# Performance work log

Hardware: AMD Instinct MI355X
Metric: run time of the kernel (lower is better)

## Reference

```python
"""Hybrid interleaved decoder trunk: DEPTH layers alternating two token mixers.

Even layers: differential attention (Diff-Transformer) with ALiBi, headwise RMSNorm
and a Mamba-style SiLU gate path. Odd layers: chunked causal spatial-gating MLP
(gMLP SGU over 128-position chunks, 8 channel groups) with a Mamba-style SiLU gate
path. Each layer: x += mixer(rmsnorm(x)); x += sigmoid(x W_g) * (p[i] W_p).
Final RMSNorm.

Inputs: x (BATCH, SEQ, D_MODEL) f32, p (DEPTH, BATCH, SEQ, 256) f32, weights.
Output: (BATCH, SEQ, D_MODEL).
"""
import math
import jax, jax.numpy as jnp
from jax import lax
import numpy as np

D_MODEL = 1024
BATCH = 8
SEQ = 4096
DEPTH = 4

N_MIXERS = 2
ATTN_HEADS = 8
ATTN_HEAD_DIM = D_MODEL // (2 * ATTN_HEADS)
ATTN_V_DIM = 2 * ATTN_HEAD_DIM
ATTN_WIDTH = ATTN_HEADS * ATTN_V_DIM
ATTN_IN = 4 * ATTN_WIDTH
Q_BLOCK = 128
LAMBDA_STD = 0.1
SGU_EXPAND = 2
SGU_WIDTH = SGU_EXPAND * D_MODEL
SGU_GROUPS = 8
SGU_GROUP_DIM = SGU_WIDTH // SGU_GROUPS
SGU_IN = 3 * SGU_WIDTH
CHUNK = 128
PLE_DIM = 256

N_ATTN_LAYERS = (DEPTH + 1) // 2
N_SGU_LAYERS = DEPTH // 2
NORM_EPS = 1e-6
SUBLN_EPS = 1e-5
LN_EPS = 1e-5


def rms_norm(x, g, eps=NORM_EPS):
    xf = x.astype(jnp.float32)
    y = xf * lax.rsqrt(jnp.mean(xf * xf, axis=-1, keepdims=True) + eps)
    return (y * g.astype(jnp.float32)).astype(x.dtype)


def layer_norm(x, g, b, eps=LN_EPS):
    xf = x.astype(jnp.float32)
    mu = jnp.mean(xf, axis=-1, keepdims=True)
    xc = xf - mu
    var = jnp.mean(xc * xc, axis=-1, keepdims=True)
    y = xc * lax.rsqrt(var + eps) * g.astype(jnp.float32) + b.astype(jnp.float32)
    return y.astype(x.dtype)


def alibi_slopes(n_heads):
    return jnp.asarray(2.0 ** (-8.0 * np.arange(1, n_heads + 1) / n_heads), dtype=jnp.float32)


def diff_attention_mixer(h, w_in, lam_q1, lam_k1, lam_q2, lam_k2, subln_g, w_out, lambda_init):
    B, S, _ = h.shape
    H, dh, dv = ATTN_HEADS, ATTN_HEAD_DIM, ATTN_V_DIM
    z = h @ w_in
    q, k, v, gate = jnp.split(z, 4, axis=-1)
    q = q.reshape(B, S, H, 2, dh)
    k = k.reshape(B, S, H, 2, dh)
    q1, q2 = q[..., 0, :], q[..., 1, :]
    k1, k2 = k[..., 0, :], k[..., 1, :]
    v = v.reshape(B, S, H, dv)
    f32 = jnp.float32
    lam = (jnp.exp(jnp.sum(lam_q1.astype(f32) * lam_k1.astype(f32)))
           - jnp.exp(jnp.sum(lam_q2.astype(f32) * lam_k2.astype(f32))) + lambda_init)
    slopes = alibi_slopes(H)
    scale = dh ** -0.5
    key_pos = jnp.arange(S)
    n_blocks = S // Q_BLOCK

    def block(i):
        start = i * Q_BLOCK
        qb1 = lax.dynamic_slice_in_dim(q1, start, Q_BLOCK, axis=1)
        qb2 = lax.dynamic_slice_in_dim(q2, start, Q_BLOCK, axis=1)
        qpos = start + jnp.arange(Q_BLOCK)
        dist = (qpos[:, None] - key_pos[None, :]).astype(f32)
        causal = dist >= 0
        bias = -slopes[:, None, None] * dist[None]

        def probs(qb, kk):
            s = jnp.einsum('bqhd,bkhd->bhqk', qb, kk).astype(f32) * scale + bias
            s = jnp.where(causal, s, -jnp.inf)
            return jax.nn.softmax(s, axis=-1)

        a = probs(qb1, k1) - lam * probs(qb2, k2)
        return jnp.einsum('bhqk,bkhd->bqhd', a.astype(v.dtype), v)

    o = lax.map(block, jnp.arange(n_blocks))
    o = jnp.moveaxis(o, 0, 1).reshape(B, S, H, dv)
    o = rms_norm(o, subln_g, SUBLN_EPS) * (1.0 - lambda_init)
    o = o.reshape(B, S, ATTN_WIDTH) * jax.nn.silu(gate)
    return o @ w_out


def sgu_mixer(h, w_in, ln_g, ln_b, w_s, b_s, w_out):
    B, S, _ = h.shape
    z = h @ w_in
    uv = jax.nn.gelu(z[..., :2 * SGU_WIDTH], approximate=False)
    gate = z[..., 2 * SGU_WIDTH:]
    u, v = jnp.split(uv, 2, axis=-1)
    v = layer_norm(v, ln_g, ln_b)
    v = v.reshape(B, S // CHUNK, CHUNK, SGU_GROUPS, SGU_GROUP_DIM)
    causal = jnp.tril(jnp.ones((CHUNK, CHUNK), dtype=w_s.dtype))
    mixed = (jnp.einsum('gts,bcsgd->bctgd', w_s * causal, v)
             + b_s.T[:, :, None])
    y = u * mixed.reshape(B, S, SGU_WIDTH) * jax.nn.silu(gate)
    return y @ w_out


def setup_inputs(seed: int = 0) -> dict:
    key = jax.random.key(seed)
    ks = jax.random.split(key, 24)
    nrm = jax.random.normal
    D = D_MODEL
    na, ns = N_ATTN_LAYERS, N_SGU_LAYERS
    return {
        "x": nrm(ks[0], (BATCH, SEQ, D), jnp.float32),
        "p": nrm(ks[1], (DEPTH, BATCH, SEQ, PLE_DIM), jnp.float32),
        "attn_norm": 1.0 + 0.02 * nrm(ks[2], (na, D), jnp.float32),
        "attn_w_in": nrm(ks[3], (na, D, ATTN_IN), jnp.float32) * D ** -0.5,
        "attn_lam_q1": LAMBDA_STD * nrm(ks[4], (na, ATTN_HEAD_DIM), jnp.float32),
        "attn_lam_k1": LAMBDA_STD * nrm(ks[5], (na, ATTN_HEAD_DIM), jnp.float32),
        "attn_lam_q2": LAMBDA_STD * nrm(ks[6], (na, ATTN_HEAD_DIM), jnp.float32),
        "attn_lam_k2": LAMBDA_STD * nrm(ks[7], (na, ATTN_HEAD_DIM), jnp.float32),
        "attn_subln": 1.0 + 0.02 * nrm(ks[8], (na, ATTN_V_DIM), jnp.float32),
        "attn_w_out": nrm(ks[9], (na, ATTN_WIDTH, D), jnp.float32) * ATTN_WIDTH ** -0.5,
        "sgu_norm": 1.0 + 0.02 * nrm(ks[10], (ns, D), jnp.float32),
        "sgu_w_in": nrm(ks[11], (ns, D, SGU_IN), jnp.float32) * D ** -0.5,
        "sgu_ln_g": 1.0 + 0.02 * nrm(ks[12], (ns, SGU_WIDTH), jnp.float32),
        "sgu_ln_b": 0.02 * nrm(ks[13], (ns, SGU_WIDTH), jnp.float32),
        "sgu_w_s": nrm(ks[14], (ns, SGU_GROUPS, CHUNK, CHUNK), jnp.float32) * CHUNK ** -0.5,
        "sgu_b_s": 1.0 + 0.02 * nrm(ks[15], (ns, SGU_GROUPS, CHUNK), jnp.float32),
        "sgu_w_out": nrm(ks[16], (ns, SGU_WIDTH, D), jnp.float32) * SGU_WIDTH ** -0.5,
        "ple_proj": nrm(ks[17], (DEPTH, PLE_DIM, D), jnp.float32) * PLE_DIM ** -0.5,
        "ple_gate": nrm(ks[18], (DEPTH, D, D), jnp.float32) * D ** -0.5,
        "final_norm": 1.0 + 0.02 * nrm(ks[19], (D,), jnp.float32),
    }


def reference(x, p, attn_norm, attn_w_in, attn_lam_q1, attn_lam_k1, attn_lam_q2, attn_lam_k2,
              attn_subln, attn_w_out, sgu_norm, sgu_w_in, sgu_ln_g, sgu_ln_b, sgu_w_s, sgu_b_s,
              sgu_w_out, ple_proj, ple_gate, final_norm):
    for i in range(DEPTH):
        j = i // N_MIXERS
        if i % N_MIXERS == 0:
            lambda_init = 0.8 - 0.6 * math.exp(-0.3 * i)
            h = rms_norm(x, attn_norm[j])
            x = x + diff_attention_mixer(h, attn_w_in[j], attn_lam_q1[j], attn_lam_k1[j],
                                         attn_lam_q2[j], attn_lam_k2[j], attn_subln[j],
                                         attn_w_out[j], lambda_init)
        else:
            h = rms_norm(x, sgu_norm[j])
            x = x + sgu_mixer(h, sgu_w_in[j], sgu_ln_g[j], sgu_ln_b[j], sgu_w_s[j],
                              sgu_b_s[j], sgu_w_out[j])
        x = x + (p[i] @ ple_proj[i]) * jax.nn.sigmoid(x @ ple_gate[i])
    return rms_norm(x, final_norm)
```

## Files before the change

kernel.hip:

```cpp
#include <hip/hip_runtime.h>
#include <hip/hip_cooperative_groups.h>
#include <cstdio>
#include <cstdint>
namespace cg = cooperative_groups;

#define DI __device__ __forceinline__
typedef unsigned short bf16_t;
typedef short bf16x8 __attribute__((ext_vector_type(8)));
typedef short s16x4 __attribute__((ext_vector_type(4)));
typedef float f32x2 __attribute__((ext_vector_type(2)));
typedef float f32x4 __attribute__((ext_vector_type(4)));
typedef float f32x16 __attribute__((ext_vector_type(16)));
typedef __bf16 bf16x2v __attribute__((ext_vector_type(2)));
typedef unsigned u32x2 __attribute__((ext_vector_type(2)));
typedef unsigned u32x4 __attribute__((ext_vector_type(4)));

constexpr int T_ = 32768, S_ = 4096;
constexpr size_t MiB = 1024 * 1024;
constexpr size_t OFF_XB = 0, OFF_BIG = 64 * MiB, OFF_WIN = 448 * MiB, OFF_WOA = 460 * MiB, OFF_WOS = 464 * MiB, OFF_WP = 472 * MiB,
                 OFF_WG = 474 * MiB, OFF_PB = 482 * MiB, OFF_SS = 498 * MiB, OFF_VST = 500 * MiB, OFF_WSB = 508 * MiB;
constexpr int LDS_BYTES = 128 * 1024;
#define LOG2E 1.4426950408889634f

struct Params {
    const float *x, *p, *attn_norm, *attn_w_in, *lq1, *lk1, *lq2, *lk2, *subln, *attn_w_out, *sgu_norm, *sgu_w_in, *ln_g, *ln_b, *w_s, *b_s,
        *sgu_w_out, *ple_proj, *ple_gate, *final_norm;
    float* out;
    char* ws;
    float lam_init0, lam_init2;
};

DI int otid() { int t = threadIdx.x; asm volatile("" : "+v"(t)); return t; }
DI unsigned pk2(float a, float b) { f32x2 v = {a, b}; return __builtin_bit_cast(unsigned, __builtin_convertvector(v, bf16x2v)); }
DI bf16_t f2bf(float a) { return (bf16_t)(pk2(a, 0.f) & 0xffffu); }
DI float bflo(unsigned u) { return __uint_as_float(u << 16); }
DI float bfhi(unsigned u) { return __uint_as_float(u & 0xffff0000u); }
DI float sigmoidf_(float x) { return __builtin_amdgcn_rcpf(1.f + __builtin_amdgcn_exp2f(-x * LOG2E)); }
DI float siluf_(float x) { return x * sigmoidf_(x); }
DI f32x2 gelu_pk(f32x2 v) {
    const f32x2 av = __builtin_elementwise_abs(v), d = av * 0.2316418882f + 1.0f;
    f32x2 t; t.x = __builtin_amdgcn_rcpf(d.x); t.y = __builtin_amdgcn_rcpf(d.y);
    f32x2 q = t * 0.5307027145f + (-0.7265760135f); q = q * t + 0.7107068705f; q = q * t + (-0.142248368f); q = q * t + 0.127414796f; q = q * t;
    const f32x2 s = (v * v) * (-0.72134752044f);
    f32x2 e; e.x = __builtin_amdgcn_exp2f(s.x); e.y = __builtin_amdgcn_exp2f(s.y);
    const f32x2 m = v * (q * e), r = v - m;
    f32x2 o; o.x = v.x < 0.f ? m.x : r.x; o.y = v.y < 0.f ? m.y : r.y; return o;
}
DI int fxr(int row) { return ((row & 3) << 2) | ((row >> 2) & 3); }

DI void conv_T(const float* src, int K, int N, bf16_t* dst, const float* gain, int nscale, float cs, char* ldsc) {
    float* lds = (float*)ldsc;
    const int tilesN = N / 64, ntile = (K / 64) * tilesN;
    for (int ti = blockIdx.x; ti < ntile; ti += gridDim.x) {
        const int tk = ti / tilesN, tn = ti % tilesN; const int tx = otid();
        __syncthreads();
#pragma unroll
        for (int i = 0; i < 8; ++i) {
            const int e = tx + i * 512, kk = e >> 6, nn = e & 63;
            float v = src[(size_t)(tk * 64 + kk) * N + tn * 64 + nn];
            if (gain) v *= gain[tk * 64 + kk];
            if (tn * 64 + nn < nscale) v *= cs;
            lds[kk * 65 + nn] = v;
        }
        __syncthreads();
#pragma unroll
        for (int i = 0; i < 8; ++i) {
            const int e = tx + i * 512, nn = e >> 6, kk = e & 63;
            dst[(size_t)(tn * 64 + nn) * K + tk * 64 + kk] = f2bf(lds[kk * 65 + nn]);
        }
    }
}
DI void conv_flat(const float* src, bf16_t* dst, size_t n) {
    const size_t nch = n / 8;
    const int tx = otid();
    for (size_t c = (size_t)blockIdx.x * 512 + tx; c < nch; c += (size_t)gridDim.x * 512) {
        const f32x4 a = *(const f32x4*)(src + c * 8), b = *(const f32x4*)(src + c * 8 + 4);
        u32x4 w; w.x = pk2(a[0], a[1]); w.y = pk2(a[2], a[3]); w.z = pk2(b[0], b[1]); w.w = pk2(b[2], b[3]);
        *(u32x4*)(dst + c * 8) = w;
    }
}

typedef __attribute__((address_space(3))) unsigned char lds_uc;
constexpr int HTB = 128 * 64 * 2;
DI int lds_byte(int r, int c) { const int st = (r >> 4) * 2 + (c >> 5), rr = r & 15, cc = c & 31, ob = rr * 64 + cc * 2; return st * 1024 + (ob ^ (((ob >> 9) & 1) << 5)); }
DI void stage_rc(int b, int& R, int& C) { const int st = b / 1024, sb = b % 1024, swz = sb ^ (((sb >> 9) & 1) << 5); R = (st >> 1) * 16 + swz / 64; C = (st & 1) * 32 + (swz % 64) / 2; }
struct Unit { int pm, pn; };
struct StaticOrder {
    int nM, nN, nwg, G, c;
    DI void init(int M, int N, int G_, int c_) { nM = M / 256; nN = N / 256; nwg = nM * nN; G = G_; c = c_; }
    DI bool next(int i, Unit& u) const {
        const long L = (long)i * G + c; if (L >= nwg) return false;
        int wgid = (int)L; { const int q = nwg / 8, r = nwg % 8, xcd = wgid % 8, off = wgid / 8; wgid = (xcd < r ? xcd * (q + 1) : r * (q + 1) + (xcd - r) * q) + off; }
        const int nig = 8 * nN, gid = wgid / nig, fm = gid * 8, gsz = (nM - fm) < 8 ? (nM - fm) : 8;
        u.pm = fm + ((wgid % nig) % gsz); u.pn = (wgid % nig) / gsz; return true;
    }
};

template <class Epi>
DI void gemm_phase(char* lds_generic, const bf16_t* A, int lda, const bf16_t* Bt, int ldb, int K, int M, int N, const Epi& E) {
    lds_uc* lds = (lds_uc*)lds_generic;
    const int tid = otid(), wid = __builtin_amdgcn_readfirstlane(tid >> 6), lane = tid & 63, wr = wid >> 2, wc = wid & 3, fr = lane & 15, fq = lane >> 4;
    StaticOrder S; S.init(M, N, gridDim.x, blockIdx.x);
    const int nt = K / 64;
    unsigned voffA[2], voffB[2];
// ... 88 lines not shown
DI float quad_sum(float v) { v += __shfl_xor(v, 16); v += __shfl_xor(v, 32); return v; }

struct EpiQKVG {
    bf16_t* out; const float* ss;
    DI void operator()(EPI_ARGS) const {
#pragma unroll
        for (int ai = 0; ai < 2; ++ai)
#pragma unroll
            for (int m = 0; m < 4; ++m) { const int row = ROW_OF(ai, m); const float rs = rs_from_ss(ss, row);
#pragma unroll
                for (int bj = 0; bj < 2; ++bj)
#pragma unroll
                    for (int n = 0; n < 2; ++n) st_bf4(out + (size_t)row * 4096 + COL_OF(bj, n), acc[ai][bj][m][n] * rs); }
    }
};
struct EpiSguIn {
    bf16_t* z; const float* ss; float* vst;
    DI void operator()(EPI_ARGS) const {
        const bool do_gelu = pn < 16, do_stats = (pn >= 8) && (pn < 16);
#pragma unroll
        for (int ai = 0; ai < 2; ++ai)
#pragma unroll
            for (int m = 0; m < 4; ++m) { const int row = ROW_OF(ai, m); const float rs = rs_from_ss(ss, row); float s1 = 0.f, s2 = 0.f;
#pragma unroll
                for (int bj = 0; bj < 2; ++bj)
#pragma unroll
                    for (int n = 0; n < 2; ++n) { f32x4 v = acc[ai][bj][m][n] * rs;
                        if (do_gelu) { const f32x2 a = gelu_pk((f32x2){v[0], v[1]}), b = gelu_pk((f32x2){v[2], v[3]}); v = (f32x4){a.x, a.y, b.x, b.y}; }
                        s1 += (v[0] + v[1]) + (v[2] + v[3]); s2 += (v[0] * v[0] + v[1] * v[1]) + (v[2] * v[2] + v[3] * v[3]);
                        st_bf4(z + (size_t)row * 6144 + COL_OF(bj, n), v); }
                if (do_stats) { s1 = quad_sum(s1); s2 = quad_sum(s2);
                    if (fq == 0) *(f32x2*)(vst + ((size_t)row * 32 + (pn - 8) * 4 + wc) * 2) = (f32x2){s1, s2}; } }
    }
};
struct EpiRes {
    const float* xin; float* xr; bf16_t* xb; int ldxb;
    DI void operator()(EPI_ARGS) const {
#pragma unroll
        for (int ai = 0; ai < 2; ++ai)
#pragma unroll
            for (int m = 0; m < 4; ++m) { const int row = ROW_OF(ai, m);
#pragma unroll
                for (int bj = 0; bj < 2; ++bj)
#pragma unroll
                    for (int n = 0; n < 2; ++n) { const int col = COL_OF(bj, n); const f32x4 v = *(const f32x4*)(xin + (size_t)row * 1024 + col) + acc[ai][bj][m][n];
                        *(f32x4*)(xr + (size_t)row * 1024 + col) = v; st_bf4(xb + (size_t)row * ldxb + col, v); } }
    }
};
struct EpiE {
    bf16_t* e; int lde;
    DI void operator()(EPI_ARGS) const {
#pragma unroll
        for (int ai = 0; ai < 2; ++ai)
#pragma unroll
            for (int m = 0; m < 4; ++m) { const int row = ROW_OF(ai, m);
#pragma unroll
                for (int bj = 0; bj < 2; ++bj)
#pragma unroll
                    for (int n = 0; n < 2; ++n) st_bf4(e + (size_t)row * lde + COL_OF(bj, n), acc[ai][bj][m][n]); }
    }
};
struct EpiGate {
    float* xr; const bf16_t* e; int lde; bf16_t* xb; float* ss;
    DI void operator()(EPI_ARGS) const {
#pragma unroll
        for (int ai = 0; ai < 2; ++ai)
#pragma unroll
            for (int m = 0; m < 4; ++m) { const int row = ROW_OF(ai, m); float s2 = 0.f;
#pragma unroll
                for (int bj = 0; bj < 2; ++bj)
#pragma unroll
                    for (int n = 0; n < 2; ++n) { const int col = COL_OF(bj, n);
                        const f32x4 xm = *(const f32x4*)(xr + (size_t)row * 1024 + col); const u32x2 ew = *(const u32x2*)(e + (size_t)row * lde + col);
                        const f32x4 g = acc[ai][bj][m][n]; f32x4 v;
                        v[0] = xm[0] + bflo(ew.x) * sigmoidf_(g[0]); v[1] = xm[1] + bfhi(ew.x) * sigmoidf_(g[1]);
                        v[2] = xm[2] + bflo(ew.y) * sigmoidf_(g[2]); v[3] = xm[3] + bfhi(ew.y) * sigmoidf_(g[3]);
                        s2 += (v[0] * v[0] + v[1] * v[1]) + (v[2] * v[2] + v[3] * v[3]);
                        *(f32x4*)(xr + (size_t)row * 1024 + col) = v; st_bf4(xb + (size_t)row * 1024 + col, v); }
                s2 = quad_sum(s2);
                if (fq == 0) ss[(size_t)row * 16 + pn * 4 + wc] = s2; }
    }
};

DI void attn_unit(bf16_t* big, int b, int h, int qb, float lam, float slope2, const float* subln_g, float oscale, char* lds) {
    int tid_ = threadIdx.x; asm volatile("" : "+v"(tid_));
    const int tid = tid_, wid = tid >> 6, lane = tid & 63, w = wid & 3, j = wid >> 2, hf = lane >> 5, l32 = lane & 31;
    const int q0 = qb * 128;
    const size_t rowbase = (size_t)b * S_;
    const float NEG_INF = -__builtin_inff();
    bf16x8 qf[4];
    { const bf16_t* Qp = big + (rowbase + q0 + 32 * w + l32) * 4096 + h * 128 + j * 64;
#pragma unroll
      for (int ks = 0; ks < 4; ++ks) qf[ks] = *(const bf16x8*)(Qp + 16 * ks + 8 * hf); }
    f32x16 o[4];
#pragma unroll
    for (int mo = 0; mo < 4; ++mo)
#pragma unroll
        for (int r = 0; r < 16; ++r) o[mo][r] = 0.f;
    float m_run = NEG_INF, l_run = 0.f;
    const int nkt = 2 * qb + 2;
    const bf16_t* Kg = big + rowbase * 4096 + 1024 + h * 128;
    const bf16_t* Vg = big + rowbase * 4096 + 2048 + h * 128;
    u32x4 rg[4];
    auto load_tile = [&](int kt) {
        const size_t key = (size_t)kt * 64 + (tid >> 3);
        rg[0] = *(const u32x4*)(Kg + key * 4096 + (tid & 7) * 8);
        rg[1] = *(const u32x4*)(Kg + key * 4096 + 64 + (tid & 7) * 8);
#pragma unroll
        for (int i = 0; i < 2; ++i) { const int c = tid + 512 * i; const size_t k2 = (size_t)kt * 64 + (c >> 4); rg[2 + i] = *(const u32x4*)(Vg + k2 * 4096 + (c & 15) * 8); }
    };
    auto store_tile = [&](char* buf) {
        { const int row = tid >> 3, ch = tid & 7; const int o_ = row * 128 + ((ch ^ (row & 7)) << 4);
          *(u32x4*)(buf + o_) = rg[0]; *(u32x4*)(buf + 8192 + o_) = rg[1]; }
#pragma unroll
        for (int i = 0; i < 2; ++i) { const int c = tid + 512 * i, row = c >> 4, ch = c & 15; *(u32x4*)(buf + 16384 + row * 256 + ((ch ^ fxr(row)) << 4)) = rg[2 + i]; }
    };
    __syncthreads();
    load_tile(nkt - 1);
    store_tile(lds);
    __syncthreads();
    const int g_blk = (lane >> 4) & 1, g_q = (lane & 15) >> 2, g_p = lane & 3;
    int it = 0;
    for (int kt = nkt - 1; kt >= 0; --kt, ++it) {
        char* buf = lds + (it & 1) * 32768;
        char* nbuf = lds + ((it + 1) & 1) * 32768;
        if (kt > 0) load_tile(kt - 1);
        const bool skip = (64 * kt > q0 + 32 * w + 31);
        if (!skip) {
            const char* kb = buf + j * 8192; const char* vb = buf + 16384;
            f32x16 st[2];
#pragma unroll
            for (int mt = 0; mt < 2; ++mt) {
#pragma unroll
                for (int r = 0; r < 16; ++r) st[mt][r] = 0.f;
#pragma unroll
                for (int ks = 0; ks < 4; ++ks) { const int row = 32 * mt + l32, ch = 2 * ks + hf;
                    const bf16x8 kf = *(const bf16x8*)(kb + row * 128 + ((ch ^ (row & 7)) << 4));
                    st[mt] = __builtin_amdgcn_mfma_f32_32x32x16_bf16(kf, qf[ks], st[mt], 0, 0, 0); }
            }
            __builtin_amdgcn_sched_barrier(0);
            const float kbias = slope2 * (float)(64 * kt - q0 + 4 * hf);
            const bool diag = (64 * kt + 63 > q0 + 32 * w);
            const int qrel = q0 + 32 * w + l32 - 64 * kt - 4 * hf;
            float tm = NEG_INF;
#pragma unroll
            for (int mt = 0; mt < 2; ++mt)
#pragma unroll
                for (int r = 0; r < 16; ++r) { const int ko = 32 * mt + (r & 3) + 8 * (r >> 2);
                    float s = st[mt][r] + (kbias + slope2 * (float)ko);
                    if (diag && ko > qrel) s = NEG_INF;
                    st[mt][r] = s; tm = fmaxf(tm, s); }
            tm = fmaxf(tm, __shfl_xor(tm, 32));
            const float mn = fmaxf(m_run, tm);
            const float alpha = __builtin_amdgcn_exp2f(m_run - mn);
            m_run = mn;
            float ps = 0.f;
#pragma unroll
            for (int mt = 0; mt < 2; ++mt)
#pragma unroll
                for (int r = 0; r < 16; ++r) { const float p = __builtin_amdgcn_exp2f(st[mt][r] - mn); st[mt][r] = p; ps += p; }
            l_run = l_run * alpha + ps;
            if (__any(alpha != 1.f)) {
#pragma unroll
                for (int mo = 0; mo < 4; ++mo)
#pragma unroll
                    for (int r = 0; r < 16; ++r) o[mo][r] *= alpha;
            }
            __builtin_amdgcn_sched_barrier(0);
            bf16x8 pf[4];
#pragma unroll
            for (int kk = 0; kk < 4; ++kk) { const int mt = kk >> 1, s8 = (kk & 1) * 8; u32x4 pw;
                pw.x = pk2(st[mt][s8 + 0], st[mt][s8 + 1]); pw.y = pk2(st[mt][s8 + 2], st[mt][s8 + 3]);
                pw.z = pk2(st[mt][s8 + 4], st[mt][s8 + 5]); pw.w = pk2(st[mt][s8 + 6], st[mt][s8 + 7]);
                pf[kk] = __builtin_bit_cast(bf16x8, pw); }
            __builtin_amdgcn_sched_barrier(0);
#pragma unroll
            for (int mo = 0; mo < 4; ++mo)
#pragma unroll
                for (int kk = 0; kk < 4; ++kk) {
                    const int row0 = 16 * kk + 4 * hf + g_q, row1 = row0 + 8, ch = 4 * mo + 2 * g_blk + (g_p >> 1);
                    const s16x4 lo = __builtin_amdgcn_ds_read_tr16_b64_v4i16((__attribute__((address_space(3))) s16x4*)(vb + row0 * 256 + ((ch ^ fxr(row0)) << 4) + 8 * (g_p & 1)));
                    const s16x4 hi = __builtin_amdgcn_ds_read_tr16_b64_v4i16((__attribute__((address_space(3))) s16x4*)(vb + row1 * 256 + ((ch ^ fxr(row1)) << 4) + 8 * (g_p & 1)));
                    const bf16x8 vf = {lo[0], lo[1], lo[2], lo[3], hi[0], hi[1], hi[2], hi[3]};
                    o[mo] = __builtin_amdgcn_mfma_f32_32x32x16_bf16(vf, pf[kk], o[mo], 0, 0, 0);
                    if (kk == 3) __builtin_amdgcn_sched_barrier(0);
                }
        }
        if (kt > 0) store_tile(nbuf);
        __syncthreads();
    }
    const float l_tot = l_run + __shfl_xor(l_run, 32);
    float inv = 1.f / l_tot; if (j == 1) inv *= lam;
    float* ex = (float*)lds;
    if (j == 1) {
#pragma unroll
        for (int mo = 0; mo < 4; ++mo)
#pragma unroll
            for (int r = 0; r < 16; ++r) ex[(w * 64 + mo * 16 + r) * 64 + lane] = o[mo][r] * inv;
    }
    __syncthreads();
    if (j == 0) {
        float sq = 0.f;
#pragma unroll
        for (int mo = 0; mo < 4; ++mo)
#pragma unroll
            for (int r = 0; r < 16; ++r) { const float v = o[mo][r] * inv - ex[(w * 64 + mo * 16 + r) * 64 + lane]; o[mo][r] = v; sq += v * v; }
        sq += __shfl_xor(sq, 32);
        const float rn = rsqrtf(sq * (1.f / 128.f) + 1e-5f) * oscale;
        bf16_t* rowp = big + (rowbase + q0 + 32 * w + l32) * 4096 + h * 128;
#pragma unroll
        for (int mo = 0; mo < 4; ++mo)
#pragma unroll
            for (int rq = 0; rq < 4; ++rq) { const int dv = 32 * mo + 8 * rq + 4 * hf;
                const u32x2 gw = *(const u32x2*)(rowp + 3072 + dv); const f32x4 sg = *(const f32x4*)(subln_g + dv);
                f32x4 v;
                v[0] = o[mo][4 * rq + 0] * rn * sg[0] * siluf_(bflo(gw.x)); v[1] = o[mo][4 * rq + 1] * rn * sg[1] * siluf_(bfhi(gw.x));
                v[2] = o[mo][4 * rq + 2] * rn * sg[2] * siluf_(bflo(gw.y)); v[3] = o[mo][4 * rq + 3] * rn * sg[3] * siluf_(bfhi(gw.y));
                st_bf4(rowp + dv, v); }
    }
}

DI void sgu_unit(bf16_t* z, int chunk, int g, const bf16_t* wsb, const float* bs, const float* lng, const float* lnb, const float* vst, char* lds) {
    int tid_ = threadIdx.x; asm volatile("" : "+v"(tid_));
    const int tid = tid_, wid = tid >> 6, lane = tid & 63, tt = wid & 3, dh = wid >> 2, hf = lane >> 5, l32 = lane & 31;
    const int t0 = chunk * 128;
    float* stt = (float*)(lds + 65536);
    __syncthreads();
    if (tid < 128) { const f32x4* pv = (const f32x4*)(vst + (size_t)(t0 + tid) * 64); float s1 = 0.f, s2 = 0.f;
#pragma unroll
        for (int i = 0; i < 16; ++i) { const f32x4 q4 = pv[i]; s1 += q4[0] + q4[2]; s2 += q4[1] + q4[3]; }
        const float mu = s1 * (1.f / 2048.f), var = s2 * (1.f / 2048.f) - mu * mu;
        stt[2 * tid] = mu; stt[2 * tid + 1] = rsqrtf(fmaxf(var, 0.f) + 1e-5f); }
    const int nks = 2 * (tt + 1);
    bf16x8 wf[8];
#pragma unroll
    for (int ks = 0; ks < 8; ++ks) { if (ks < nks) wf[ks] = *(const bf16x8*)(wsb + ((size_t)g * 128 + 32 * tt + l32) * 128 + 16 * ks + 8 * hf); else wf[ks] = (bf16x8){0, 0, 0, 0, 0, 0, 0, 0}; }
    const int ch = tid & 31;
    float gq[8], bq[8];
    { const f32x4 a = *(const f32x4*)(lng + g * 256 + ch * 8), b = *(const f32x4*)(lng + g * 256 + ch * 8 + 4), c = *(const f32x4*)(lnb + g * 256 + ch * 8), d = *(const f32x4*)(lnb + g * 256 + ch * 8 + 4);
#pragma unroll
      for (int i = 0; i < 4; ++i) { gq[i] = a[i]; gq[4 + i] = b[i]; bq[i] = c[i]; bq[4 + i] = d[i]; } }
    __syncthreads();
#pragma unroll
    for (int i = 0; i < 8; ++i) { const int row = (tid >> 5) + 16 * i;
        const u32x4 raw = *(const u32x4*)(z + (size_t)(t0 + row) * 6144 + 2048 + g * 256 + ch * 8);
        const float mu = stt[2 * row], rstd = stt[2 * row + 1];
        float f[8]; f[0] = bflo(raw.x); f[1] = bfhi(raw.x); f[2] = bflo(raw.y); f[3] = bfhi(raw.y); f[4] = bflo(raw.z); f[5] = bfhi(raw.z); f[6] = bflo(raw.w); f[7] = bfhi(raw.w);
#pragma unroll
        for (int e = 0; e < 8; ++e) f[e] = (f[e] - mu) * rstd * gq[e] + bq[e];
        u32x4 w4; w4.x = pk2(f[0], f[1]); w4.y = pk2(f[2], f[3]); w4.z = pk2(f[4], f[5]); w4.w = pk2(f[6], f[7]);
        *(u32x4*)(lds + row * 512 + ((ch ^ fxr(row)) << 4)) = w4; }
    __syncthreads();
    f32x16 acc[4];
#pragma unroll
    for (int mo = 0; mo < 4; ++mo)
#pragma unroll
        for (int r = 0; r < 16; ++r) acc[mo][r] = 0.f;
    const int g_blk = (lane >> 4) & 1, g_q = (lane & 15) >> 2, g_p = lane & 3;
#pragma unroll
    for (int ks = 0; ks < 8; ++ks) {
        if (ks < nks) {
#pragma unroll
            for (int mo = 0; mo < 4; ++mo) {
                const int row0 = 16 * ks + 8 * hf + g_q, row1 = row0 + 4, chx = 4 * (dh * 4 + mo) + 2 * g_blk + (g_p >> 1);
                const s16x4 lo = __builtin_amdgcn_ds_read_tr16_b64_v4i16((__attribute__((address_space(3))) s16x4*)(lds + row0 * 512 + ((chx ^ fxr(row0)) << 4) + 8 * (g_p & 1)));
                const s16x4 hi = __builtin_amdgcn_ds_read_tr16_b64_v4i16((__attribute__((address_space(3))) s16x4*)(lds + row1 * 512 + ((chx ^ fxr(row1)) << 4) + 8 * (g_p & 1)));
                const bf16x8 vf = {lo[0], lo[1], lo[2], lo[3], hi[0], hi[1], hi[2], hi[3]};
                acc[mo] = __builtin_amdgcn_mfma_f32_32x32x16_bf16(vf, wf[ks], acc[mo], 0, 0, 0);
            }
        }
    }
    const float bsv = bs[g * 128 + 32 * tt + l32];
    bf16_t* rowp = z + (size_t)(t0 + 32 * tt + l32) * 6144 + g * 256;
#pragma unroll
    for (int mo = 0; mo < 4; ++mo)
#pragma unroll
        for (int rq = 0; rq < 4; ++rq) { const int d = (dh * 4 + mo) * 32 + 8 * rq + 4 * hf;
            const u32x2 uw = *(const u32x2*)(rowp + d), gw = *(const u32x2*)(rowp + 4096 + d);
            f32x4 v;
            v[0] = bflo(uw.x) * (acc[mo][4 * rq + 0] + bsv) * siluf_(bflo(gw.x)); v[1] = bfhi(uw.x) * (acc[mo][4 * rq + 1] + bsv) * siluf_(bfhi(gw.x));
            v[2] = bflo(uw.y) * (acc[mo][4 * rq + 2] + bsv) * siluf_(bflo(gw.y)); v[3] = bfhi(uw.y) * (acc[mo][4 * rq + 3] + bsv) * siluf_(bfhi(gw.y));
            st_bf4(rowp + d, v); }
}

DI float wave_sum(float v) {
#pragma unroll
    for (int o = 32; o > 0; o >>= 1) v += __shfl_xor(v, o);
    return v;
}

__global__ __launch_bounds__(512) void mega_fwd(Params P) {
    extern __shared__ __attribute__((aligned(16))) char lds[];
    cg::grid_group grid = cg::this_grid();
#define WS_PTRS char* ws = P.ws; asm volatile("" : "+s"(ws)); \
    bf16_t* XB = (bf16_t*)(ws + OFF_XB); bf16_t* BIG = (bf16_t*)(ws + OFF_BIG); bf16_t* WIN = (bf16_t*)(ws + OFF_WIN); \
    bf16_t* WOA = (bf16_t*)(ws + OFF_WOA); bf16_t* WOS = (bf16_t*)(ws + OFF_WOS); bf16_t* WP = (bf16_t*)(ws + OFF_WP); bf16_t* WG = (bf16_t*)(ws + OFF_WG); \
    bf16_t* PB = (bf16_t*)(ws + OFF_PB); float* SS = (float*)(ws + OFF_SS); float* VST = (float*)(ws + OFF_VST); bf16_t* WSB = (bf16_t*)(ws + OFF_WSB); \
    (void)XB; (void)BIG; (void)WIN; (void)WOA; (void)WOS; (void)WP; (void)WG; (void)PB; (void)SS; (void)VST; (void)WSB;
    float* XR = P.out;
    const int G = gridDim.x;
    {
    WS_PTRS

    for (int jl = 0; jl < 2; ++jl) {
        conv_T(P.attn_w_out + (size_t)jl * 1024 * 1024, 1024, 1024, WOA + (size_t)jl * 1024 * 1024, nullptr, 0, 1.f, lds);
        conv_T(P.sgu_w_out + (size_t)jl * 2048 * 1024, 2048, 1024, WOS + (size_t)jl * 1024 * 2048, nullptr, 0, 1.f, lds);
    }
    for (int i = 0; i < 4; ++i) {
        conv_T(P.ple_proj + (size_t)i * 256 * 1024, 256, 1024, WP + (size_t)i * 1024 * 256, nullptr, 0, 1.f, lds);
        conv_T(P.ple_gate + (size_t)i * 1024 * 1024, 1024, 1024, WG + (size_t)i * 1024 * 1024, nullptr, 0, 1.f, lds);
    }
    conv_T(P.attn_w_in, 1024, 4096, WIN, P.attn_norm, 1024, 0.125f * LOG2E, lds);
    { const int tid = otid();
    for (size_t e = (size_t)blockIdx.x * 512 + tid; e < (size_t)2 * 8 * 128 * 128; e += (size_t)G * 512) {
        const int s = (int)(e & 127), t = (int)((e >> 7) & 127);
        WSB[e] = (s <= t) ? f2bf(P.w_s[e]) : (bf16_t)0;
    } }
    { const int tid = otid(), wid = tid >> 6, lane = tid & 63;
    for (int row = blockIdx.x * 8 + wid; row < T_; row += G * 8) {
        const float* xr = P.x + (size_t)row * 1024; float sq = 0.f;
#pragma unroll
        for (int i = 0; i < 4; ++i) { const f32x4 v = *(const f32x4*)(xr + i * 256 + lane * 4); sq += (v[0] * v[0] + v[1] * v[1]) + (v[2] * v[2] + v[3] * v[3]);
            st_bf4(XB + (size_t)row * 1024 + i * 256 + lane * 4, v); }
        sq = wave_sum(sq);
        if (lane < 16) SS[(size_t)row * 16 + lane] = (lane == 0) ? sq : 0.f;
    } }
    }
    grid.sync();

#pragma unroll 1
    for (int layer = 0; layer < 4; ++layer) {
        WS_PTRS
        const int jl = layer >> 1;
        const bool is_attn = (layer & 1) == 0;
        const float* xin = (layer == 0) ? P.x : XR;
        conv_flat(P.p + (size_t)layer * T_ * 256, PB, (size_t)T_ * 256);
        if (is_attn) {
            { EpiQKVG epi{BIG, SS}; gemm_phase(lds, XB, 1024, WIN, 1024, 1024, T_, 4096, epi); }
            grid.sync();
            {
                float lam; const int lane = otid() & 63;
                { const float a = (lane < 64) ? P.lq1[jl * 64 + lane] * P.lk1[jl * 64 + lane] : 0.f, b2 = P.lq2[jl * 64 + lane] * P.lk2[jl * 64 + lane];
                  lam = __expf(wave_sum(a)) - __expf(wave_sum(b2)) + (layer == 0 ? P.lam_init0 : P.lam_init2); }
                const float oscale = 1.f - (layer == 0 ? P.lam_init0 : P.lam_init2);
                const int xcd = blockIdx.x & 7, slot = blockIdx.x >> 3;
                if (G == 256) {
                    for (int i = 0; i < 4; ++i) {
                        const int bh = i * 16 + xcd * 2 + (slot >> 4), pq = slot & 15;
                        const int b = bh >> 3, h = bh & 7;
                        const float slope2 = exp2f(-(float)(h + 1)) * LOG2E;
                        attn_unit(BIG, b, h, 31 - pq, lam, slope2, P.subln + jl * 128, oscale, lds);
                        attn_unit(BIG, b, h, pq, lam, slope2, P.subln + jl * 128, oscale, lds);
                    }
                } else {
                    for (int u = blockIdx.x; u < 2048; u += G) {
                        const int bh = u >> 5, qb = 31 - (u & 31); const int b = bh >> 3, h = bh & 7;
                        const float slope2 = exp2f(-(float)(h + 1)) * LOG2E;
                        attn_unit(BIG, b, h, qb, lam, slope2, P.subln + jl * 128, oscale, lds);
                    }
                }
            }
            grid.sync();
            { EpiRes epi{xin, XR, BIG + 2048, 4096}; gemm_phase(lds, BIG, 4096, WOA + (size_t)jl * 1024 * 1024, 1024, 1024, T_, 1024, epi); }
            { EpiE epi{BIG + 1024, 4096}; gemm_phase(lds, PB, 256, WP + (size_t)layer * 1024 * 256, 256, 256, T_, 1024, epi); }
            grid.sync();
            if (layer + 1 < 4) conv_T(P.sgu_w_in + (size_t)jl * 1024 * 6144, 1024, 6144, WIN, P.sgu_norm + jl * 1024, 0, 1.f, lds);
            { EpiGate epi{XR, BIG + 1024, 4096, XB, SS}; gemm_phase(lds, BIG + 2048, 4096, WG + (size_t)layer * 1024 * 1024, 1024, 1024, T_, 1024, epi); }
            grid.sync();
        } else {
            { EpiSguIn epi{BIG, SS, VST}; gemm_phase(lds, XB, 1024, WIN, 1024, 1024, T_, 6144, epi); }
            grid.sync();
            for (int u = blockIdx.x; u < 2048; u += G) {
                sgu_unit(BIG, u >> 3, u & 7, WSB + (size_t)jl * 8 * 128 * 128, P.b_s + jl * 8 * 128, P.ln_g + jl * 2048, P.ln_b + jl * 2048, VST, lds);
            }
            grid.sync();
            { EpiRes epi{xin, XR, BIG + 4096, 6144}; gemm_phase(lds, BIG, 6144, WOS + (size_t)jl * 1024 * 2048, 2048, 2048, T_, 1024, epi); }
            { EpiE epi{BIG + 2048, 6144}; gemm_phase(lds, PB, 256, WP + (size_t)layer * 1024 * 256, 256, 256, T_, 1024, epi); }
            grid.sync();
            if (layer + 1 < 4) conv_T(P.attn_w_in + (size_t)(jl + 1) * 1024 * 4096, 1024, 4096, WIN, P.attn_norm + (jl + 1) * 1024, 1024, 0.125f * LOG2E, lds);
            { EpiGate epi{XR, BIG + 2048, 6144, XB, SS}; gemm_phase(lds, BIG + 4096, 6144, WG + (size_t)layer * 1024 * 1024, 1024, 1024, T_, 1024, epi); }
            grid.sync();
        }
    }
    WS_PTRS
    const int tid = otid(), wid = tid >> 6, lane = tid & 63;
    for (int row = blockIdx.x * 8 + wid; row < T_; row += G * 8) {
        const float rs = rs_from_ss(SS, row);
        float* xr = XR + (size_t)row * 1024;
#pragma unroll
        for (int i = 0; i < 4; ++i) { const int c = i * 256 + lane * 4; const f32x4 v = *(const f32x4*)(xr + c), gg = *(const f32x4*)(P.final_norm + c);
            *(f32x4*)(xr + c) = v * rs * gg; }
    }
}

extern "C" void kernel_launch(void* const* d_in, const int* in_sizes, int n_in, void* d_out, int out_size, void* d_ws, size_t ws_size, hipStream_t stream) {
    static int grid_blocks = 0;
    if (!grid_blocks) {
        int dev = 0, cus = 0, per_cu = 0;
        hipGetDevice(&dev);
        hipDeviceGetAttribute(&cus, hipDeviceAttributeMultiprocessorCount, dev);
        hipFuncSetAttribute((const void*)mega_fwd, hipFuncAttributeMaxDynamicSharedMemorySize, LDS_BYTES);
        hipOccupancyMaxActiveBlocksPerMultiprocessor(&per_cu, mega_fwd, 512, LDS_BYTES);
        if (per_cu < 1) per_cu = 1;
        grid_blocks = cus * 1;
    }
    Params P{};
    const float** pp = (const float**)&P;
    for (int i = 0; i < 20; ++i) pp[i] = (const float*)d_in[i];
    P.out = (float*)d_out; P.ws = (char*)d_ws;
    P.lam_init0 = 0.2f; P.lam_init2 = (float)(0.8 - 0.6 * 0.54881163609402643);
    void* args[] = {&P};
    hipError_t e = hipLaunchCooperativeKernel((void*)mega_fwd, dim3(grid_blocks), dim3(512), args, LDS_BYTES, stream);
    if (e != hipSuccess) fprintf(stderr, "cooperative launch failed: %s (grid %d)\n", hipGetErrorString(e), grid_blocks);
}
```

Measured before the change: 5.836 ms.

## Replace grid.sync with hierarchical XCD barrier and separate attention output buffer

Replaces most cooperative-groups grid syncs inside the layer loop with a custom two-level barrier: blocks first sync within their XCD via atomic counters, then one representative per XCD syncs globally. Attention output now goes to a separate contiguous buffer (OSP, 1024 columns) instead of overwriting Q in the 4096-wide BIG buffer, so the out-projection GEMM reads a dense operand. Attention work is distributed via a generic strided loop over 1024 pair units rather than a hard-coded G==256 path, and kernel params are read through the kernarg pointer. It also adds a PROBE_ATTN_REPS macro, a spin timeout fallback, and risks subtle memory-ordering bugs in the hand-rolled barrier.

```diff
diff --git a/kernel.hip b/kernel.hip
--- a/kernel.hip
+++ b/kernel.hip
@@ -18,8 +18,11 @@
 constexpr int T_ = 32768, S_ = 4096;
 constexpr size_t MiB = 1024 * 1024;
 constexpr size_t OFF_XB = 0, OFF_BIG = 64 * MiB, OFF_WIN = 448 * MiB, OFF_WOA = 460 * MiB, OFF_WOS = 464 * MiB, OFF_WP = 472 * MiB,
-                 OFF_WG = 474 * MiB, OFF_PB = 482 * MiB, OFF_SS = 498 * MiB, OFF_VST = 500 * MiB, OFF_WSB = 508 * MiB;
+                 OFF_WG = 474 * MiB, OFF_PB = 482 * MiB, OFF_SS = 498 * MiB, OFF_VST = 500 * MiB, OFF_WSB = 508 * MiB, OFF_BAR = 509 * MiB;
 constexpr int LDS_BYTES = 128 * 1024;
+#ifndef PROBE_ATTN_REPS
+#define PROBE_ATTN_REPS 1
+#endif
 #define LOG2E 1.4426950408889634f
 
 struct Params {
@@ -274,7 +277,7 @@
     }
 };
 
-DI void attn_unit(bf16_t* big, int b, int h, int qb, float lam, float slope2, const float* subln_g, float oscale, char* lds) {
+DI void attn_unit(bf16_t* big, bf16_t* osp, int b, int h, int qb, float lam, float slope2, const float* subln_g, float oscale, char* lds) {
     int tid_ = threadIdx.x; asm volatile("" : "+v"(tid_));
     const int tid = tid_, wid = tid >> 6, lane = tid & 63, w = wid & 3, j = wid >> 2, hf = lane >> 5, l32 = lane & 31;
     const int q0 = qb * 128;
@@ -399,7 +402,8 @@
             for (int r = 0; r < 16; ++r) { const float v = o[mo][r] * inv - ex[(w * 64 + mo * 16 + r) * 64 + lane]; o[mo][r] = v; sq += v * v; }
         sq += __shfl_xor(sq, 32);
         const float rn = rsqrtf(sq * (1.f / 128.f) + 1e-5f) * oscale;
-        bf16_t* rowp = big + (rowbase + q0 + 32 * w + l32) * 4096 + h * 128;
+        const bf16_t* rowp = big + (rowbase + q0 + 32 * w + l32) * 4096 + h * 128;
+        bf16_t* orow = osp + (rowbase + q0 + 32 * w + l32) * 1024 + h * 128;
 #pragma unroll
         for (int mo = 0; mo < 4; ++mo)
 #pragma unroll
@@ -408,7 +412,7 @@
                 f32x4 v;
                 v[0] = o[mo][4 * rq + 0] * rn * sg[0] * siluf_(bflo(gw.x)); v[1] = o[mo][4 * rq + 1] * rn * sg[1] * siluf_(bfhi(gw.x));
                 v[2] = o[mo][4 * rq + 2] * rn * sg[2] * siluf_(bflo(gw.y)); v[3] = o[mo][4 * rq + 3] * rn * sg[3] * siluf_(bfhi(gw.y));
-                st_bf4(rowp + dv, v); }
+                st_bf4(orow + dv, v); }
     }
 }
 
@@ -481,107 +485,177 @@
     return v;
 }
 
-__global__ __launch_bounds__(512) void mega_fwd(Params P) {
+#define XB_TMO      128
+#define XB_XCNT(j)  (256  + 64 * (j))
+#define XB_XSUB(j)  (1280 + 64 * (j))
+#define XB_XGEN(j)  (2304 + 64 * (j))
+#define XB_TOP      3328
+#define XB_TOPGEN   3392
+#define XCD_BAR_WORDS 3456
+#define XB_SPIN_CAP (1u << 18)
+#define LAS __attribute__((address_space(3)))
+DI unsigned xb_ld(unsigned* p)              { return __hip_atomic_load(p, __ATOMIC_RELAXED, __HIP_MEMORY_SCOPE_AGENT); }
+DI unsigned xb_add(unsigned* p, unsigned v) { return __hip_atomic_fetch_add(p, v, __ATOMIC_RELAXED, __HIP_MEMORY_SCOPE_AGENT); }
+DI unsigned xb_xcc_id() { return (unsigned)__builtin_amdgcn_s_getreg((3 << 11) | 20) & 0xFu; }
+#define XB_SPIN(cond, bar) do { unsigned _sp = 0; while (cond) { __builtin_amdgcn_s_sleep(1); \
+    if ((++_sp & 255u) == 0u) { if (xb_ld(&(bar)[XB_TMO])) break; if (_sp > XB_SPIN_CAP) { atomicAdd(&(bar)[XB_TMO], 1u); break; } } } } while (0)
+struct XcdBarrier { unsigned* bar; unsigned x; volatile LAS unsigned* st; };
+DI XcdBarrier xcd_barrier_post(unsigned* bar, volatile LAS unsigned* st) {
+    XcdBarrier b; b.bar = bar; b.x = xb_xcc_id(); b.st = st;
+    if (threadIdx.x == 0) (void)xb_add(&bar[XB_XCNT(b.x)], 1u);
+    return b;
+}
+DI void xcd_barrier_complete(unsigned* bar, unsigned x, unsigned& nloc, unsigned& nx) {
+    const unsigned G = gridDim.x * gridDim.y * gridDim.z;
+    unsigned sum, cnt, mine, sp = 0u;
+    for (;;) {
+        sum = 0u; cnt = 0u; mine = 0u;
+#pragma unroll
+        for (unsigned j = 0; j < 16; ++j) { const unsigned c = xb_ld(&bar[XB_XCNT(j)]); sum += c; cnt += (c > 0u) ? 1u : 0u; mine = (j == x) ? c : mine; }
+        if (sum == G) break;
+        __builtin_amdgcn_s_sleep(1);
+        if ((++sp & 255u) == 0u) { if (xb_ld(&bar[XB_TMO])) break; if (sp > XB_SPIN_CAP) { atomicAdd(&bar[XB_TMO], 1u); break; } }
+    }
+    nloc = mine > 0u ? mine : 1u; nx = cnt > 0u ? cnt : 1u;
+}
+DI void xcd_barrier(const XcdBarrier& b) {
+    asm volatile("s_waitcnt vmcnt(0)" ::: "memory");
+    __syncthreads();
+    if (threadIdx.x == 0) {
+        unsigned* bar = b.bar;
+        __builtin_amdgcn_s_waitcnt(0);
+        unsigned nloc = b.st[0], nx = b.st[1];
+        if (nloc == 0u) { xcd_barrier_complete(bar, b.x, nloc, nx); b.st[0] = nloc; b.st[1] = nx; }
+        const unsigned old = xb_add(&bar[XB_XSUB(b.x)], 1u);
+        const unsigned gen = old / nloc;
+        if (old + 1u == (gen + 1u) * nloc) {
+            __builtin_amdgcn_fence(__ATOMIC_RELEASE, "agent");
+            asm volatile("s_waitcnt vmcnt(0)" ::: "memory");
+            const unsigned og = xb_add(&bar[XB_TOP], 1u);
+            const unsigned tg = og / nx;
+            if (og + 1u == (tg + 1u) * nx) xb_add(&bar[XB_TOPGEN], 1u);
+            else XB_SPIN(xb_ld(&bar[XB_TOPGEN]) == tg, bar);
+            __builtin_amdgcn_fence(__ATOMIC_ACQUIRE, "agent");
+            xb_add(&bar[XB_XGEN(b.x)], 1u);
+            asm volatile("s_waitcnt vmcnt(0)" ::: "memory");
+        } else {
+            XB_SPIN(xb_ld(&bar[XB_XGEN(b.x)]) == gen, bar);
+            __builtin_amdgcn_fence(__ATOMIC_ACQUIRE, "agent");
+            asm volatile("s_waitcnt vmcnt(0)" ::: "memory");
+        }
+    }
+    __syncthreads();
+}
+
+typedef const __attribute__((address_space(4))) Params* kparams_t;
+#define KP kparams_t pp = (kparams_t)__builtin_amdgcn_kernarg_segment_ptr(); asm volatile("" : "+s"(pp)); char* ws = pp->ws; (void)ws;
+#define W_XB ((bf16_t*)(ws + OFF_XB))
+#define W_BIG ((bf16_t*)(ws + OFF_BIG))
+#define W_OSP ((bf16_t*)(ws + OFF_BIG + 256 * MiB))
+#define W_WIN ((bf16_t*)(ws + OFF_WIN))
+#define W_WOA ((bf16_t*)(ws + OFF_WOA))
+#define W_WOS ((bf16_t*)(ws + OFF_WOS))
+#define W_WP ((bf16_t*)(ws + OFF_WP))
+#define W_WG ((bf16_t*)(ws + OFF_WG))
+#define W_PB ((bf16_t*)(ws + OFF_PB))
+#define W_SS ((float*)(ws + OFF_SS))
+#define W_VST ((float*)(ws + OFF_VST))
+#define W_WSB ((bf16_t*)(ws + OFF_WSB))
+
+__global__ __launch_bounds__(512) void mega_fwd(Params P_unused) {
     extern __shared__ __attribute__((aligned(16))) char lds[];
     cg::grid_group grid = cg::this_grid();
-#define WS_PTRS char* ws = P.ws; asm volatile("" : "+s"(ws)); \
-    bf16_t* XB = (bf16_t*)(ws + OFF_XB); bf16_t* BIG = (bf16_t*)(ws + OFF_BIG); bf16_t* WIN = (bf16_t*)(ws + OFF_WIN); \
-    bf16_t* WOA = (bf16_t*)(ws + OFF_WOA); bf16_t* WOS = (bf16_t*)(ws + OFF_WOS); bf16_t* WP = (bf16_t*)(ws + OFF_WP); bf16_t* WG = (bf16_t*)(ws + OFF_WG); \
-    bf16_t* PB = (bf16_t*)(ws + OFF_PB); float* SS = (float*)(ws + OFF_SS); float* VST = (float*)(ws + OFF_VST); bf16_t* WSB = (bf16_t*)(ws + OFF_WSB); \
-    (void)XB; (void)BIG; (void)WIN; (void)WOA; (void)WOS; (void)WP; (void)WG; (void)PB; (void)SS; (void)VST; (void)WSB;
-    float* XR = P.out;
     const int G = gridDim.x;
+    __shared__ uint4 xb_words;
+    if (threadIdx.x == 0) xb_words = make_uint4(0u, 0u, 0u, 0u);
     {
-    WS_PTRS
-
-    for (int jl = 0; jl < 2; ++jl) {
-        conv_T(P.attn_w_out + (size_t)jl * 1024 * 1024, 1024, 1024, WOA + (size_t)jl * 1024 * 1024, nullptr, 0, 1.f, lds);
-        conv_T(P.sgu_w_out + (size_t)jl * 2048 * 1024, 2048, 1024, WOS + (size_t)jl * 1024 * 2048, nullptr, 0, 1.f, lds);
-    }
-    for (int i = 0; i < 4; ++i) {
-        conv_T(P.ple_proj + (size_t)i * 256 * 1024, 256, 1024, WP + (size_t)i * 1024 * 256, nullptr, 0, 1.f, lds);
-        conv_T(P.ple_gate + (size_t)i * 1024 * 1024, 1024, 1024, WG + (size_t)i * 1024 * 1024, nullptr, 0, 1.f, lds);
-    }
-    conv_T(P.attn_w_in, 1024, 4096, WIN, P.attn_norm, 1024, 0.125f * LOG2E, lds);
-    { const int tid = otid();
-    for (size_t e = (size_t)blockIdx.x * 512 + tid; e < (size_t)2 * 8 * 128 * 128; e += (size_t)G * 512) {
-        const int s = (int)(e & 127), t = (int)((e >> 7) & 127);
-        WSB[e] = (s <= t) ? f2bf(P.w_s[e]) : (bf16_t)0;
-    } }
-    { const int tid = otid(), wid = tid >> 6, lane = tid & 63;
-    for (int row = blockIdx.x * 8 + wid; row < T_; row += G * 8) {
-        const float* xr = P.x + (size_t)row * 1024; float sq = 0.f;
-#pragma unroll
-        for (int i = 0; i < 4; ++i) { const f32x4 v = *(const f32x4*)(xr + i * 256 + lane * 4); sq += (v[0] * v[0] + v[1] * v[1]) + (v[2] * v[2] + v[3] * v[3]);
-            st_bf4(XB + (size_t)row * 1024 + i * 256 + lane * 4, v); }
-        sq = wave_sum(sq);
-        if (lane < 16) SS[(size_t)row * 16 + lane] = (lane == 0) ? sq : 0.f;
-    } }
+        KP
+        for (int jl = 0; jl < 2; ++jl) {
+            conv_T(pp->attn_w_out + (size_t)jl * 1024 * 1024, 1024, 1024, W_WOA + (size_t)jl * 1024 * 1024, nullptr, 0, 1.f, lds);
+            conv_T(pp->sgu_w_out + (size_t)jl * 2048 * 1024, 2048, 1024, W_WOS + (size_t)jl * 1024 * 2048, nullptr, 0, 1.f, lds);
+        }
+        for (int i = 0; i < 4; ++i) {
+            conv_T(pp->ple_proj + (size_t)i * 256 * 1024, 256, 1024, W_WP + (size_t)i * 1024 * 256, nullptr, 0, 1.f, lds);
+            conv_T(pp->ple_gate + (size_t)i * 1024 * 1024, 1024, 1024, W_WG + (size_t)i * 1024 * 1024, nullptr, 0, 1.f, lds);
+        }
+        if (blockIdx.x == 0) { unsigned* bar = (unsigned*)(ws + OFF_BAR); for (int i = threadIdx.x; i < XCD_BAR_WORDS; i += 512) bar[i] = 0u; }
+        conv_T(pp->attn_w_in, 1024, 4096, W_WIN, pp->attn_norm, 1024, 0.125f * LOG2E, lds);
+        { const int tid = otid(); const float* wsrc = pp->w_s; bf16_t* wdst = W_WSB;
+          for (size_t e = (size_t)blockIdx.x * 512 + tid; e < (size_t)2 * 8 * 128 * 128; e += (size_t)G * 512) {
+              const int s = (int)(e & 127), t = (int)((e >> 7) & 127);
+              wdst[e] = (s <= t) ? f2bf(wsrc[e]) : (bf16_t)0; } }
+        { const int tid = otid(), wid = tid >> 6, lane = tid & 63; const float* x = pp->x; bf16_t* XB = W_XB; float* SS = W_SS;
+          for (int row = blockIdx.x * 8 + wid; row < T_; row += G * 8) {
+              const float* xr = x + (size_t)row * 1024; float sq = 0.f;
+#pragma unroll
+              for (int i = 0; i < 4; ++i) { const f32x4 v = *(const f32x4*)(xr + i * 256 + lane * 4); sq += (v[0] * v[0] + v[1] * v[1]) + (v[2] * v[2] + v[3] * v[3]);
+                  st_bf4(XB + (size_t)row * 1024 + i * 256 + lane * 4, v); }
+              sq = wave_sum(sq);
+              if (lane < 16) SS[(size_t)row * 16 + lane] = (lane == 0) ? sq : 0.f; } }
     }
     grid.sync();
+    XcdBarrier xb;
+    { KP xb = xcd_barrier_post((unsigned*)(ws + OFF_BAR), (volatile LAS unsigned*)&xb_words); }
 
 #pragma unroll 1
     for (int layer = 0; layer < 4; ++layer) {
-        WS_PTRS
         const int jl = layer >> 1;
-        const bool is_attn = (layer & 1) == 0;
-        const float* xin = (layer == 0) ? P.x : XR;
-        conv_flat(P.p + (size_t)layer * T_ * 256, PB, (size_t)T_ * 256);
-        if (is_attn) {
-            { EpiQKVG epi{BIG, SS}; gemm_phase(lds, XB, 1024, WIN, 1024, 1024, T_, 4096, epi); }
-            grid.sync();
-            {
+        { KP conv_flat(pp->p + (size_t)layer * T_ * 256, W_PB, (size_t)T_ * 256); }
+        if ((layer & 1) == 0) {
+            { KP EpiQKVG epi{W_BIG, W_SS}; gemm_phase(lds, W_XB, 1024, W_WIN, 1024, 1024, T_, 4096, epi); }
+            xcd_barrier(xb);
+            for (int rep = 0; rep < PROBE_ATTN_REPS; ++rep) {
+                KP
                 float lam; const int lane = otid() & 63;
-                { const float a = (lane < 64) ? P.lq1[jl * 64 + lane] * P.lk1[jl * 64 + lane] : 0.f, b2 = P.lq2[jl * 64 + lane] * P.lk2[jl * 64 + lane];
-                  lam = __expf(wave_sum(a)) - __expf(wave_sum(b2)) + (layer == 0 ? P.lam_init0 : P.lam_init2); }
-                const float oscale = 1.f - (layer == 0 ? P.lam_init0 : P.lam_init2);
-                const int xcd = blockIdx.x & 7, slot = blockIdx.x >> 3;
-                if (G == 256) {
-                    for (int i = 0; i < 4; ++i) {
-                        const int bh = i * 16 + xcd * 2 + (slot >> 4), pq = slot & 15;
-                        const int b = bh >> 3, h = bh & 7;
-                        const float slope2 = exp2f(-(float)(h + 1)) * LOG2E;
-                        attn_unit(BIG, b, h, 31 - pq, lam, slope2, P.subln + jl * 128, oscale, lds);
-                        attn_unit(BIG, b, h, pq, lam, slope2, P.subln + jl * 128, oscale, lds);
-                    }
-                } else {
-                    for (int u = blockIdx.x; u < 2048; u += G) {
-                        const int bh = u >> 5, qb = 31 - (u & 31); const int b = bh >> 3, h = bh & 7;
-                        const float slope2 = exp2f(-(float)(h + 1)) * LOG2E;
-                        attn_unit(BIG, b, h, qb, lam, slope2, P.subln + jl * 128, oscale, lds);
-                    }
+                const float li = (layer == 0 ? pp->lam_init0 : pp->lam_init2);
+                { const float a = pp->lq1[jl * 64 + lane] * pp->lk1[jl * 64 + lane], b2 = pp->lq2[jl * 64 + lane] * pp->lk2[jl * 64 + lane];
+                  lam = __expf(wave_sum(a)) - __expf(wave_sum(b2)) + li; }
+                const float oscale = 1.f - li;
+                const float* sg = pp->subln + jl * 128;
+                bf16_t* BIG = W_BIG; bf16_t* OSP = W_OSP;
+#pragma unroll 1
+                for (int pr = blockIdx.x; pr < 1024; pr += G) {
+                    const int c = pr & 255, i = pr >> 8, xcd = c & 7, slot = c >> 3;
+                    const int bh = i * 16 + xcd * 2 + (slot >> 4), pq = slot & 15, b = bh >> 3, h = bh & 7;
+                    const float slope2 = exp2f(-(float)(h + 1)) * LOG2E;
+                    attn_unit(BIG, OSP, b, h, 31 - pq, lam, slope2, sg, oscale, lds);
+                    attn_unit(BIG, OSP, b, h, pq, lam, slope2, sg, oscale, lds);
                 }
             }
-            grid.sync();
-            { EpiRes epi{xin, XR, BIG + 2048, 4096}; gemm_phase(lds, BIG, 4096, WOA + (size_t)jl * 1024 * 1024, 1024, 1024, T_, 1024, epi); }
-            { EpiE epi{BIG + 1024, 4096}; gemm_phase(lds, PB, 256, WP + (size_t)layer * 1024 * 256, 256, 256, T_, 1024, epi); }
-            grid.sync();
-            if (layer + 1 < 4) conv_T(P.sgu_w_in + (size_t)jl * 1024 * 6144, 1024, 6144, WIN, P.sgu_norm + jl * 1024, 0, 1.f, lds);
-            { EpiGate epi{XR, BIG + 1024, 4096, XB, SS}; gemm_phase(lds, BIG + 2048, 4096, WG + (size_t)layer * 1024 * 1024, 1024, 1024, T_, 1024, epi); }
-            grid.sync();
+            xcd_barrier(xb);
+            { KP EpiRes epi{layer == 0 ? pp->x : pp->out, pp->out, W_BIG + 2048, 4096}; gemm_phase(lds, W_OSP, 1024, W_WOA + (size_t)jl * 1024 * 1024, 1024, 1024, T_, 1024, epi); }
+            { KP EpiE epi{W_BIG + 1024, 4096}; gemm_phase(lds, W_PB, 256, W_WP + (size_t)layer * 1024 * 256, 256, 256, T_, 1024, epi); }
+            xcd_barrier(xb);
+            { KP conv_T(pp->sgu_w_in + (size_t)jl * 1024 * 6144, 1024, 6144, W_WIN, pp->sgu_norm + jl * 1024, 0, 1.f, lds); }
+            { KP EpiGate epi{pp->out, W_BIG + 1024, 4096, W_XB, W_SS}; gemm_phase(lds, W_BIG + 2048, 4096, W_WG + (size_t)layer * 1024 * 1024, 1024, 1024, T_, 1024, epi); }
+            xcd_barrier(xb);
         } else {
-            { EpiSguIn epi{BIG, SS, VST}; gemm_phase(lds, XB, 1024, WIN, 1024, 1024, T_, 6144, epi); }
-            grid.sync();
-            for (int u = blockIdx.x; u < 2048; u += G) {
-                sgu_unit(BIG, u >> 3, u & 7, WSB + (size_t)jl * 8 * 128 * 128, P.b_s + jl * 8 * 128, P.ln_g + jl * 2048, P.ln_b + jl * 2048, VST, lds);
-            }
-            grid.sync();
-            { EpiRes epi{xin, XR, BIG + 4096, 6144}; gemm_phase(lds, BIG, 6144, WOS + (size_t)jl * 1024 * 2048, 2048, 2048, T_, 1024, epi); }
-            { EpiE epi{BIG + 2048, 6144}; gemm_phase(lds, PB, 256, WP + (size_t)layer * 1024 * 256, 256, 256, T_, 1024, epi); }
-            grid.sync();
-            if (layer + 1 < 4) conv_T(P.attn_w_in + (size_t)(jl + 1) * 1024 * 4096, 1024, 4096, WIN, P.attn_norm + (jl + 1) * 1024, 1024, 0.125f * LOG2E, lds);
-            { EpiGate epi{XR, BIG + 2048, 6144, XB, SS}; gemm_phase(lds, BIG + 4096, 6144, WG + (size_t)layer * 1024 * 1024, 1024, 1024, T_, 1024, epi); }
-            grid.sync();
-        }
-    }
-    WS_PTRS
-    const int tid = otid(), wid = tid >> 6, lane = tid & 63;
-    for (int row = blockIdx.x * 8 + wid; row < T_; row += G * 8) {
-        const float rs = rs_from_ss(SS, row);
-        float* xr = XR + (size_t)row * 1024;
-#pragma unroll
-        for (int i = 0; i < 4; ++i) { const int c = i * 256 + lane * 4; const f32x4 v = *(const f32x4*)(xr + c), gg = *(const f32x4*)(P.final_norm + c);
-            *(f32x4*)(xr + c) = v * rs * gg; }
+            { KP EpiSguIn epi{W_BIG, W_SS, W_VST}; gemm_phase(lds, W_XB, 1024, W_WIN, 1024, 1024, T_, 6144, epi); }
+            xcd_barrier(xb);
+            { KP
+              const bf16_t* wsb = W_WSB + (size_t)jl * 8 * 128 * 128; const float* bs = pp->b_s + jl * 8 * 128; const float* lg = pp->ln_g + jl * 2048; const float* lb = pp->ln_b + jl * 2048;
+              bf16_t* BIG = W_BIG; const float* VST = W_VST;
+#pragma unroll 1
+              for (int u = blockIdx.x; u < 2048; u += G) sgu_unit(BIG, u >> 3, u & 7, wsb, bs, lg, lb, VST, lds); }
+            xcd_barrier(xb);
+            { KP EpiRes epi{pp->out, pp->out, W_BIG + 4096, 6144}; gemm_phase(lds, W_BIG, 6144, W_WOS + (size_t)jl * 1024 * 2048, 2048, 2048, T_, 1024, epi); }
+            { KP EpiE epi{W_BIG + 2048, 6144}; gemm_phase(lds, W_PB, 256, W_WP + (size_t)layer * 1024 * 256, 256, 256, T_, 1024, epi); }
+            xcd_barrier(xb);
+            if (layer + 1 < 4) { KP conv_T(pp->attn_w_in + (size_t)(jl + 1) * 1024 * 4096, 1024, 4096, W_WIN, pp->attn_norm + (jl + 1) * 1024, 1024, 0.125f * LOG2E, lds); }
+            { KP EpiGate epi{pp->out, W_BIG + 2048, 6144, W_XB, W_SS}; gemm_phase(lds, W_BIG + 4096, 6144, W_WG + (size_t)layer * 1024 * 1024, 1024, 1024, T_, 1024, epi); }
+            xcd_barrier(xb);
+        }
+    }
+    {
+        KP
+        const int tid = otid(), wid = tid >> 6, lane = tid & 63; float* XR = pp->out; const float* SS = W_SS; const float* fg = pp->final_norm;
+        for (int row = blockIdx.x * 8 + wid; row < T_; row += G * 8) {
+            const float rs = rs_from_ss(SS, row);
+            float* xr = XR + (size_t)row * 1024;
+#pragma unroll
+            for (int i = 0; i < 4; ++i) { const int c = i * 256 + lane * 4; const f32x4 v = *(const f32x4*)(xr + c), gg = *(const f32x4*)(fg + c);
+                *(f32x4*)(xr + c) = v * rs * gg; }
+        }
     }
 }
 
```

New measurement: 5.500 ms. 5.8% less time.
